# Kernel tuning notes

Hardware: AMD Instinct MI355X
Metric: run time of the kernel (lower is better)

## Reference

```python
import math
import jax
import jax.numpy as jnp
from jax import lax

D_MODEL = 1024
BATCH = 8
SEQ = 2048
DEPTH = 2
DEC_BATCH = 128
DEC_SEQ = 4
PAST_LEN = 16384

HEAD_DIM = 64
N_MIXERS = 4
HEADS = D_MODEL // (N_MIXERS * HEAD_DIM)
RET_DK = HEAD_DIM
RET_DV = HEAD_DIM
GLA_DK = HEAD_DIM // 2
GLA_DV = HEAD_DIM
GLA_GATE_RANK = 16
GLA_GATE_NORM = 16.0
HG_DK = HEAD_DIM
HG_DV = HEAD_DIM
GDN_DK = HEAD_DIM
GDN_DV = HEAD_DIM
CONV_W = 4
GDN_CONV_CH = HEADS * (2 * GDN_DK + GDN_DV)
MIX_WIDTH = HEADS * (RET_DV + GLA_DV + HG_DV + GDN_DV)
D_FF = ((8 * D_MODEL // 3 + 127) // 128) * 128
CHUNK = 64
ROPE_BASE = 10000.0
LN_EPS = 1e-5
RMS_EPS = 1e-6
ALPHA = (2.0 * DEPTH) ** 0.25
DEEPNORM_BETA = (8.0 * DEPTH) ** -0.25
N_MOD = 9
MIX_COLS = (
    HEADS * RET_DK, HEADS * RET_DK, HEADS * RET_DV, HEADS * RET_DV,
    HEADS * GLA_DK, HEADS * GLA_DK, HEADS * GLA_DV, GLA_GATE_RANK, HEADS * GLA_DV,
    HEADS * HG_DK, HEADS * HG_DK, HEADS * HG_DV, HEADS * HG_DV,
    GDN_CONV_CH, HEADS, HEADS, HEADS * GDN_DV,
)
IN_COLS = sum(MIX_COLS)


def _layer_norm(x, g, b):
    xf = x.astype(jnp.float32)
    mu = jnp.mean(xf, axis=-1, keepdims=True)
    var = jnp.mean(jnp.square(xf - mu), axis=-1, keepdims=True)
    y = (xf - mu) * lax.rsqrt(var + LN_EPS)
    return (y * g.astype(jnp.float32) + b.astype(jnp.float32)).astype(x.dtype)


def _rms(x, g=None):
    xf = x.astype(jnp.float32)
    y = xf * lax.rsqrt(jnp.mean(jnp.square(xf), axis=-1, keepdims=True) + RMS_EPS)
    return y if g is None else y * g.astype(jnp.float32)


def _l2norm(x):
    xf = x.astype(jnp.float32)
    return xf * lax.rsqrt(jnp.sum(jnp.square(xf), axis=-1, keepdims=True) + RMS_EPS)


def _rotary(x, pos):
    half = x.shape[-1] // 2
    inv = ROPE_BASE ** (-jnp.arange(half, dtype=jnp.float32) / half)
    ang = pos[:, None] * inv[None, :]
    cos = jnp.cos(ang)[None, :, None, :]
    sin = jnp.sin(ang)[None, :, None, :]
    x1, x2 = x[..., :half], x[..., half:]
    return jnp.concatenate([x1 * cos - x2 * sin, x1 * sin + x2 * cos], axis=-1)


def _swiglu(h, wi, wo):
    a, b = jnp.split(h @ wi, 2, axis=-1)
    return (jax.nn.silu(a) * b) @ wo


def _split_cols(t):
    out, start = [], 0
    for w in MIX_COLS:
        out.append(t[..., start:start + w])
        start += w
    return out


def _chunking(T):
    c = min(CHUNK, T)
    return c, -(-T // c) * c


def _prep(t, tp, c):
    t = jnp.swapaxes(t, 1, 2).astype(jnp.float32)
    b, h, T, d = t.shape
    t = jnp.pad(t, ((0, 0), (0, 0), (0, tp - T), (0, 0)))
    return jnp.moveaxis(t.reshape(b, h, tp // c, c, d), 2, 0)


def _unchunk(o, T):
    nc, b, h, c, d = o.shape
    o = jnp.moveaxis(o, 0, 2).reshape(b, h, nc * c, d)[:, :, :T]
    return jnp.swapaxes(o, 1, 2)


def _gla_scan(q, k, v, g, s0):
    T = q.shape[1]
    c, tp = _chunking(T)
    xs = tuple(_prep(t, tp, c) for t in (q, k, v, g))
    causal = jnp.tril(jnp.ones((c, c), dtype=bool))[:, :, None]

    def step(S, inp):
        qc, kc, vc, gc = inp
        G = jnp.cumsum(gc, axis=2)
        diff = G[:, :, :, None, :] - G[:, :, None, :, :]
        decay = jnp.where(causal, jnp.exp(jnp.where(causal, diff, 0.0)), 0.0)
        att = jnp.einsum('bhtd,bhsd,bhtsd->bhts', qc, kc, decay)
        o = att @ vc + (qc * jnp.exp(G)) @ S
        gl = G[:, :, -1:, :]
        S = jnp.exp(gl[:, :, 0, :, None]) * S + jnp.einsum('bhsd,bhsv->bhdv', kc * jnp.exp(gl - G), vc)
        return S, o

    s, o = lax.scan(step, s0.astype(jnp.float32), xs)
    return _unchunk(o, T), s.astype(s0.dtype)


def _gdn_scan(q, k, v, beta, g, s0):
    T = q.shape[1]
    c, tp = _chunking(T)
    xs = tuple(_prep(t, tp, c) for t in (q, k, v, beta[..., None], g[..., None]))
    incl = jnp.tril(jnp.ones((c, c), dtype=bool))
    strict = jnp.tril(jnp.ones((c, c), dtype=bool), -1)
    eye = jnp.eye(c, dtype=jnp.float32)

    def step(S, inp):
        qc, kc, vc, bc, gc = inp
        G = jnp.cumsum(gc, axis=2)
        diff = G - jnp.swapaxes(G, -1, -2)
        L = jnp.where(incl, jnp.exp(jnp.where(incl, diff, 0.0)), 0.0)
        a = jnp.where(strict, bc * (kc @ jnp.swapaxes(kc, -1, -2)) * L, 0.0)
        tm = eye + a
        u = lax.linalg.triangular_solve(tm, bc * vc, left_side=True, lower=True, unit_diagonal=True)
        w = lax.linalg.triangular_solve(tm, bc * jnp.exp(G) * kc, left_side=True, lower=True, unit_diagonal=True)
        delta = u - w @ S
        o = ((qc @ jnp.swapaxes(kc, -1, -2)) * L) @ delta + (qc * jnp.exp(G)) @ S
        gl = G[:, :, -1:, :]
        S = jnp.exp(gl) * S + jnp.swapaxes(kc * jnp.exp(gl - G), -1, -2) @ delta
        return S, o

    s, o = lax.scan(step, s0.astype(jnp.float32), xs)
    return _unchunk(o, T), s.astype(s0.dtype)


def _causal_conv(u, buf, w):
    T = u.shape[1]
    up = jnp.concatenate([buf.astype(u.dtype), u], axis=1)
    out = sum(up[:, i:i + T] * w[i] for i in range(CONV_W))
    return out, up[:, -(CONV_W - 1):].astype(buf.dtype)


def _token_mixing(h, pos, lb_l, st, l, p):
    B, T, _ = h.shape
    f32 = jnp.float32
    ret_s, gla_s, hg_s, gdn_s, conv_s = st
    (rq, rk, rv, rg, aq, ak, av, alr, ag, hq, hf, hi, hg, dqkv, db, da, dg) = _split_cols(h @ p['w_in'][l])
    heads = lambda t: t.reshape(B, T, HEADS, -1)

    q = _rotary(heads(rq).astype(f32), pos)
    k = _rotary(heads(rk).astype(f32), pos) * RET_DK ** -0.5
    ret_decay = jnp.log(1.0 - 2.0 ** (-5.0 - jnp.arange(HEADS, dtype=f32)))
    g = jnp.broadcast_to(ret_decay[:, None], (B, T, HEADS, RET_DK))
    o_ret, ret_s = _gla_scan(q, k, heads(rv), g, ret_s)
    o_ret = _rms(o_ret) * jax.nn.silu(heads(rg).astype(f32))

    gk = jax.nn.log_sigmoid((alr @ p['gla_wg'][l] + p['gla_bg'][l]).astype(f32)) / GLA_GATE_NORM
    o_gla, gla_s = _gla_scan(heads(aq).astype(f32) * GLA_DK ** -0.5, heads(ak), heads(av), heads(gk), gla_s)
    o_gla = _rms(o_gla, p['gla_norm'][l]) * jax.nn.silu(heads(ag).astype(f32))

    zf = heads(hf.astype(f32))
    lbh = lb_l.reshape(HEADS, HG_DK)
    log_f = jnp.log(lbh + (1.0 - lbh) * jax.nn.sigmoid(zf))
    k_h = (1.0 - lbh) * jax.nn.sigmoid(-zf)
    q_h = jax.nn.silu(heads(hq).astype(f32)) * HG_DK ** -0.5
    o_hg, hg_s = _gla_scan(q_h, k_h, heads(hi), log_f, hg_s)
    o_hg = _rms(o_hg, p['hg_norm'][l]) * jax.nn.silu(heads(hg).astype(f32))

    u, conv_s = _causal_conv(dqkv, conv_s, p['gdn_conv'][l])
    u = jax.nn.silu(u)
    uq, uk, uv = jnp.split(u, [HEADS * GDN_DK, 2 * HEADS * GDN_DK], axis=-1)
    q_d = _l2norm(heads(uq)) * GDN_DK ** -0.5
    k_d = _l2norm(heads(uk))
    beta = jax.nn.sigmoid(db.astype(f32))
    g_d = -jnp.exp(p['gdn_a_log'][l].astype(f32)) * jax.nn.softplus(da.astype(f32) + p['gdn_dt_bias'][l].astype(f32))
    o_gdn, gdn_s = _gdn_scan(q_d, k_d, heads(uv), beta, g_d, gdn_s)
    o_gdn = _rms(o_gdn, p['gdn_norm'][l]) * jax.nn.silu(heads(dg).astype(f32))

    o = jnp.concatenate([t.reshape(B, T, -1) for t in (o_ret, o_gla, o_hg, o_gdn)], axis=-1).astype(h.dtype)
    return o @ p['w_out'][l], (ret_s, gla_s, hg_s, gdn_s, conv_s)


def _layer(x, c, pos, l, st, p, lb):
    mod = jax.nn.silu(c) @ p['ada_w'][l] + p['ada_b'][l]
    sh1, sc1, gt1, sh2, sc2, gt2, sh3, sc3, gt3 = jnp.split(mod[:, None, :], N_MOD, axis=-1)
    h = x * (1.0 + sc1) + sh1
    x = _layer_norm(ALPHA * x + 0.5 * (1.0 + gt1) * _swiglu(h, p['ffn1_wi'][l], p['ffn1_wo'][l]),
                    p['ln_g'][l, 0], p['ln_b'][l, 0])
    h = x * (1.0 + sc2) + sh2
    m, new_st = _token_mixing(h, pos, lb[l], st, l, p)
    x = _layer_norm(ALPHA * x + (1.0 + gt2) * m, p['ln_g'][l, 1], p['ln_b'][l, 1])
    h = x * (1.0 + sc3) + sh3
    x = _layer_norm(ALPHA * x + 0.5 * (1.0 + gt3) * _swiglu(h, p['ffn2_wi'][l], p['ffn2_wo'][l]),
                    p['ln_g'][l, 2], p['ln_b'][l, 2])
    return x, new_st


def _trunk(x, c, pos, states, p, lb):
    new = []
    for l in range(DEPTH):
        x, st = _layer(x, c, pos, l, tuple(s[l] for s in states), p, lb)
        new.append(st)
    return x, tuple(jnp.stack([n[i] for n in new]) for i in range(len(states)))


def setup_inputs(seed: int = 0) -> dict:
    key = jax.random.key(seed)
    ks = jax.random.split(key, 32)
    f32 = jnp.float32
    d = D_MODEL

    def nrm(k, shape, s):
        return jax.random.normal(k, shape, f32) * s

    u_a = jax.random.uniform(ks[26], (DEPTH, HEADS), f32, 1.0, 16.0)
    u_dt = jax.random.uniform(ks[27], (DEPTH, HEADS), f32)
    dt = jnp.exp(u_dt * (math.log(0.1) - math.log(0.001)) + math.log(0.001))
    return {
        'x_prompt': nrm(ks[0], (BATCH, SEQ, d), 1.0),
        'x_sample': nrm(ks[1], (DEC_BATCH, DEC_SEQ, d), 1.0),
        'state_ret': nrm(ks[2], (DEPTH, DEC_BATCH, HEADS, RET_DK, RET_DV), 0.5),
        'state_gla': nrm(ks[3], (DEPTH, DEC_BATCH, HEADS, GLA_DK, GLA_DV), 0.5),
        'state_hgrn': nrm(ks[4], (DEPTH, DEC_BATCH, HEADS, HG_DK, HG_DV), 0.5),
        'state_gdn': nrm(ks[5], (DEPTH, DEC_BATCH, HEADS, GDN_DK, GDN_DV), 0.5),
        'state_gdn_conv': nrm(ks[6], (DEPTH, DEC_BATCH, CONV_W - 1, GDN_CONV_CH), 1.0),
        'c_prompt': nrm(ks[7], (BATCH, d), 1.0),
        'c_sample': nrm(ks[8], (DEC_BATCH, d), 1.0),
        'ada_w': nrm(ks[9], (DEPTH, d, N_MOD * d), 0.1 * d ** -0.5),
        'ada_b': nrm(ks[10], (DEPTH, N_MOD * d), 0.02),
        'ln_g': 1.0 + nrm(ks[11], (DEPTH, 3, d), 0.02),
        'ln_b': nrm(ks[12], (DEPTH, 3, d), 0.02),
        'ffn1_wi': nrm(ks[13], (DEPTH, d, 2 * D_FF), d ** -0.5),
        'ffn1_wo': nrm(ks[14], (DEPTH, D_FF, d), D_FF ** -0.5 * DEEPNORM_BETA),
        'ffn2_wi': nrm(ks[15], (DEPTH, d, 2 * D_FF), d ** -0.5),
# ... rest of the reference not shown
```

## Files before the change

### kernel.hip

```cpp
#include <hip/hip_runtime.h>
#include <hip/hip_cooperative_groups.h>
#include <cstdio>
#include <cstdint>
namespace cg = cooperative_groups;
namespace pg8 {
#define PG8_LAS __attribute__((address_space(3)))
typedef unsigned short bf16_t;
typedef short bf16x8 __attribute__((ext_vector_type(8)));
typedef float f32x4 __attribute__((ext_vector_type(4)));
typedef unsigned u32x4 __attribute__((ext_vector_type(4)));
constexpr int BM = 256, BK = 64, HALF = 128, HTB = HALF * BK * 2  , STAGE_BYTES = 8 * HTB, NXCD = 8, WGM = 8;

__host__ __device__ __forceinline__ int lds_byte(int r, int c) { const int st = (r >> 4) * 2 + (c >> 5), rr = r & 15, cc = c & 31, ob = rr * 64 + cc * 2; return st * 1024 + (ob ^ (((ob >> 9) & 1) << 5)); }
__host__ __device__ __forceinline__ void stage_rc(int b, int& R, int& C) { const int st = b / 1024, sb = b % 1024, swz = sb ^ (((sb >> 9) & 1) << 5); R = (st >> 1) * 16 + swz / 64; C = (st & 1) * 32 + (swz % 64) / 2; }
__host__ __device__ __forceinline__ int perm32(int rho) { const int n = rho >> 4, i = rho & 15; return 8 * (i >> 2) + 4 * n + (i & 3); }

struct Unit { int pm, pn, k0, nt; };
struct Gemm { const bf16_t* A; const bf16_t* Bt; int M, N, K; };

struct StaticOrder {
    int nM, nN, nwg, G, c, ntf;
    __host__ __device__ void init(int M, int N, int G_, int c_, int K_ = 1024) { nM = M / BM; nN = N / BM; nwg = nM * nN; G = G_; c = c_; ntf = K_ / BK; }
    __host__ __device__ bool next(int i, Unit& u) const {
        const long L = (long)i * G + c; if (L >= nwg) return false;
// ... 161 lines not shown
    }
    PG8_WAIT_V(0);
    if constexpr (!ALIGN_EPI) { if (wr == 0) PG8_BAR; }
    PG8_BAR;
    if constexpr (Epi::AFTER_DRAIN) { E.fused(acc, cur, wr, wc, fr, fq, lds, wid, lane); S.done(cur); }
#undef PG8_SA
#undef PG8_SB
#undef PG8_STAGE
#undef PG8_LDA
#undef PG8_LDB
#undef PG8_MMA
#undef PG8_WAIT_V
#undef PG8_WAIT_L
#undef PG8_BAR
#undef PG8_SCHED
}
}
#define PG8_SP2 true
#define PG8_ALIGN true

constexpr int D = 1024, TP = 2048, BP = 8, BS = 128, TS = 4;
constexpr int MP = BP * TP, MS = BS * TS, M = MP + MS;
constexpr int DFF = 2816, NWI = 2 * DFF, NIN = 3864, NINP = 4096, NMODC = 9216, NB = BP + BS;
constexpr int SBW = 1664, SFW = 392;
constexpr float LN_EPS = 1e-5f, RMS_EPS = 1e-6f;
constexpr float ALPHA = 1.41421356237f;
constexpr int C_RQ = 0, C_RK = 256, C_RV = 512, C_RG = 768, C_AQ = 1024, C_AK = 1152, C_AV = 1280, C_ALR = 1536, C_AG = 1552,
              C_HQ = 1808, C_HF = 2064, C_HI = 2320, C_HG = 2576, C_DQKV = 2832, C_DB = 3600, C_DA = 3604, C_DG = 3608;
constexpr int SB_RQ = 0, SB_RK = 256, SB_AQ = 512, SB_HQ = 640, SB_DQ = 896, SB_DK = 1152, SB_DV = 1408;
constexpr int SF_ADEC = 0, SF_HF = 128, SF_BETA = 384, SF_DDEC = 388;
constexpr size_t O_Y = 0;
constexpr size_t O_PRET = (size_t)M * D;
constexpr size_t O_PGLA = O_PRET + 2ull * BP * 4 * 64 * 64;
constexpr size_t O_PHG = O_PGLA + 2ull * BP * 4 * 32 * 64;
constexpr size_t O_PGDN = O_PHG + 2ull * BP * 4 * 64 * 64;
constexpr size_t O_PCONV = O_PGDN + 2ull * BP * 4 * 64 * 64;
constexpr size_t O_SRET = O_PCONV + 2ull * BP * 3 * 768;
constexpr size_t O_SGLA = O_SRET + 2ull * BS * 4 * 64 * 64;
constexpr size_t O_SHG = O_SGLA + 2ull * BS * 4 * 32 * 64;
constexpr size_t O_SGDN = O_SHG + 2ull * BS * 4 * 64 * 64;
constexpr size_t O_SCONV = O_SGDN + 2ull * BS * 4 * 64 * 64;
constexpr size_t O_END = O_SCONV + 2ull * BS * 3 * 768;

constexpr size_t MiB = 1u << 20;
constexpr size_t WS_ROPE = 1 * MiB;
constexpr size_t WS_AC = 2 * MiB;
constexpr size_t WS_MOD = 3 * MiB;
constexpr size_t WS_W = 13 * MiB;
constexpr size_t W_WI1 = 0, W_WO1 = 11 * MiB, W_WI2 = W_WO1 + 5 * MiB + MiB / 2, W_WO2 = W_WI2 + 11 * MiB, W_WIN = W_WO2 + 5 * MiB + MiB / 2, W_WOUT = W_WIN + 8 * MiB, W_LAYER = 43 * MiB;
constexpr size_t WS_H = WS_W + 2 * W_LAYER;
constexpr size_t WS_BIG = WS_H + 33 * MiB;
constexpr size_t WS_SB = WS_BIG + 132 * MiB;
constexpr size_t WS_SF = WS_SB + 54 * MiB;
// ... 252 lines not shown
            const int kb = r / 176, nb = r % 176, n0 = nb * 32;
            const int half = n0 / DFF, j = n0 - half * DFF, t = j >> 7, jj = j & 127;
            transpose_item((f ? args.in[15] : args.in[13]) + (size_t)l * D * NWI, D, NWI, (bf16*)(wl + (f ? W_WI2 : W_WI1)), 256 * t + 128 * half + jj, scr, kb * 64, n0, lane);
        } else { r -= I_WI;
            const int kb = r / 32, nb = r % 32;
            transpose_item((f ? args.in[16] : args.in[14]) + (size_t)l * DFF * D, DFF, D, (bf16*)(wl + (f ? W_WO2 : W_WO1)), nb * 32, scr, kb * 64, nb * 32, lane);
        }
        return;
    }
    r -= 2 * (I_WI + I_WO);
    if (r < I_WIN) { const int kb = r / 121, nb = r % 121;
        transpose_item(args.in[17] + (size_t)l * D * NIN, D, NIN, (bf16*)(wl + W_WIN), nb * 32, scr, kb * 64, nb * 32, lane); return; }
    r -= I_WIN;
    if (r < I_WOUT) { const int kb = r / 32, nb = r % 32;
        transpose_item(args.in[27] + (size_t)l * D * D, D, D, (bf16*)(wl + W_WOUT), nb * 32, scr, kb * 64, nb * 32, lane); return; }
    r -= I_WOUT;
    { const int kb = r / 288, nb = r % 288;
        transpose_item(args.in[9] + (size_t)l * D * NMODC, D, NMODC, (bf16*)(ws + WS_BIG), l * NMODC + nb * 32, scr, kb * 64, nb * 32, lane); }
}

__device__ __forceinline__ void p0_prologue(const Args& args, LAS unsigned char* lds_) {
    const Ctx C = make_ctx(args, lds_);
    LAS float* scr = (LAS float*)(C.lds + C.wave * 16384);
    for (int it = C.gw; it < I_LAYER + I_ADA; it += C.NGW) {
        if (it < I_LAYER) convert_item(args, C.ws, 0, it, scr, C.lane);
        else convert_item(args, C.ws, 1, I_MAIN + (it - I_LAYER), scr, C.lane);
    }
    const int gt = C.gw * 64 + C.lane, NGT = C.NGW * 64;
    for (int i = gt; i < 2 * 224 * 128; i += NGT) { const int l = i / (224 * 128), rr = (i / 128) % 224, ch = i & 127;
        *(v4u*)(C.ws + WS_W + (size_t)l * W_LAYER + W_WIN + ((size_t)(3872 + rr) * 1024 + ch * 8) * 2) = (v4u){0u, 0u, 0u, 0u}; }
    for (int i = gt; i < 256 * 256; i += NGT) { const int row = i >> 8, c4 = (i & 255) * 4;
        v2u o = (v2u){0u, 0u};
        if (row < NB) { const float* src = row < BP ? args.in[7] + (size_t)row * D : args.in[8] + (size_t)(row - BP) * D; const f32x4 v = *(const f32x4*)(src + c4);
            o.x = pk2(siluf_(v.x), siluf_(v.y)); o.y = pk2(siluf_(v.z), siluf_(v.w)); }
        *(v2u*)(C.ws + WS_AC + ((size_t)row * D + c4) * 2) = o; }
    for (int i = gt; i < 2052 * 32; i += NGT) { const int p = i >> 5, j = i & 31; const double pos = p < 2048 ? (double)p : (double)(16384 + (p - 2048));
        double inv = 1.0; for (int q = 0; q < j; ++q) inv *= 0.7498942093324559;
        const double ang = pos * inv; const double n = rint(ang * 0.15915494309189535);
        const float rr = (float)((ang - n * 6.283185307179586) - n * 2.4492935982947064e-16);
        ((f32x2*)(C.ws + WS_ROPE))[i] = (f32x2){__cosf(rr), __sinf(rr)}; }
}

__device__ __forceinline__ void p2_modulate0(const Args& args, LAS unsigned char* lds_) {
    const Ctx C = make_ctx(args, lds_);
    const float* MOD = (const float*)(C.ws + WS_MOD); bf16* H = (bf16*)(C.ws + WS_H);
    for (int r = C.gw; r < M; r += C.NGW) {
        const float* xr = r < MP ? args.in[0] + (size_t)r * D : args.in[1] + (size_t)(r - MP) * D;
        const float* modr = MOD + (size_t)batch_of_row(r) * NMODC;
#pragma unroll
// ... 46 lines not shown

struct PrepRaw { unsigned short rq1[4], rq2[4], rk1[4], rk2[4], aq[2], hf[4], hq[4], dx[12], db, da; v4u alr0, alr1; };
__device__ __forceinline__ void prep_load(PrepRaw& x, const bf16* P, int lane) {
    const int j = lane & 31;
#pragma unroll
    for (int h = 0; h < 4; ++h) { x.rq1[h] = P[C_RQ + h * 64 + j]; x.rq2[h] = P[C_RQ + h * 64 + 32 + j]; x.rk1[h] = P[C_RK + h * 64 + j]; x.rk2[h] = P[C_RK + h * 64 + 32 + j]; }
    x.alr0 = *(const v4u*)(P + C_ALR); x.alr1 = *(const v4u*)(P + C_ALR + 8);
#pragma unroll
    for (int i = 0; i < 2; ++i) x.aq[i] = P[C_AQ + lane + 64 * i];
#pragma unroll
    for (int i = 0; i < 4; ++i) { x.hf[i] = P[C_HF + lane + 64 * i]; x.hq[i] = P[C_HQ + lane + 64 * i]; }
#pragma unroll
    for (int i = 0; i < 12; ++i) x.dx[i] = P[C_DQKV + lane + 64 * i];
    x.db = P[C_DB + (lane & 3)]; x.da = P[C_DA + (lane & 3)];
}

__device__ __forceinline__ void prep_phase(const Args& args, LAS unsigned char* lds_, int l) {
    const Ctx C = make_ctx(args, lds_);
    const bf16* PROJ = (const bf16*)(C.ws + WS_BIG); bf16* SB = (bf16*)(C.ws + WS_SB); float* SF = (float*)(C.ws + WS_SF);
    const f32x2* ROPE = (const f32x2*)(C.ws + WS_ROPE);
    const int lane = C.lane;
    const float* wg = args.in[18] + (size_t)l * 16 * 128; const float* bg = args.in[19] + (size_t)l * 128;
    const float* cw = args.in[21] + (size_t)l * 4 * 768;
    constexpr int CH = 9;
    const int r0 = C.gw * CH, r1 = min(r0 + CH, M);
    if (r0 >= M) return;
    float lbv[4];
#pragma unroll
    for (int i = 0; i < 4; ++i) { lbv[i] = 0.f; if (l == 1) lbv[i] = 1.0f / (1.0f + expf(args.in[20][lane + 64 * i] - args.in[20][256 + lane + 64 * i])); }
    const float a_neg = -expf(args.in[22][l * 4 + (lane & 3)]), dtb = args.in[23][l * 4 + (lane & 3)];
    const float bg0 = bg[lane], bg1 = bg[lane + 64];
    float w1[12], w2[12], w3[12];
    auto load_window = [&](int r) {
        const bool isp = r < MP; const int rs = r - MP; const int b = isp ? (r >> 11) : (rs >> 2), t = isp ? (r & 2047) : (rs & 3);
        const float* cst = args.in[6] + ((size_t)(l * BS + b) * 3) * 768;
#pragma unroll
        for (int i = 0; i < 12; ++i) { const int ch = lane + 64 * i; const bf16* Pc = PROJ + (size_t)r * NINP + C_DQKV + ch;
            w1[i] = t >= 1 ? bf2f(Pc[-1 * NINP]) : (isp ? 0.f : cst[2 * 768 + ch]);
            w2[i] = t >= 2 ? bf2f(Pc[-2 * NINP]) : (isp ? 0.f : cst[(1 + t) * 768 + ch]);
            w3[i] = t >= 3 ? bf2f(Pc[-3 * NINP]) : (isp ? 0.f : cst[t * 768 + ch]); }
    };
    PrepRaw A; prep_load(A, PROJ + (size_t)r0 * NINP, lane);
    load_window(r0);
#pragma unroll 1
    for (int r = r0; r < r1; ++r) {
        PrepRaw B = A;
        if (r + 1 < r1) prep_load(B, PROJ + (size_t)(r + 1) * NINP, lane);
        int zo = 0; asm volatile("" : "+v"(zo));
        const bool isp = r < MP; const int rs = r - MP;
        const int b = isp ? (r >> 11) : (rs >> 2), t = isp ? (r & 2047) : (rs & 3);
        const int ridx = isp ? t : 2048 + t;
        bf16* sb = SB + (size_t)r * SBW; float* sf = SF + (size_t)r * SFW;
        { const int j = lane & 31; const bool hi = lane >= 32; const f32x2 cs = ROPE[ridx * 32 + j];
#pragma unroll
          for (int h = 0; h < 4; ++h) {
              const float q1 = bf2f(A.rq1[h]), q2 = bf2f(A.rq2[h]), k1 = bf2f(A.rk1[h]), k2 = bf2f(A.rk2[h]);
              const float qo = hi ? (q1 * cs.y + q2 * cs.x) : (q1 * cs.x - q2 * cs.y);
              const float ko = hi ? (k1 * cs.y + k2 * cs.x) : (k1 * cs.x - k2 * cs.y);
              sb[SB_RQ + h * 64 + lane] = (bf16)(pk2(qo, 0.f) & 0xffffu);
              sb[SB_RK + h * 64 + lane] = (bf16)(pk2(ko * 0.125f, 0.f) & 0xffffu);
          } }
        { const unsigned aw[8] = {A.alr0.x, A.alr0.y, A.alr0.z, A.alr0.w, A.alr1.x, A.alr1.y, A.alr1.z, A.alr1.w};
          float x0 = bg0, x1 = bg1;
#pragma unroll
          for (int i = 0; i < 8; ++i) { const float a0 = bflo(aw[i]), a1 = bfhi(aw[i]);
              x0 += a0 * wg[(2 * i) * 128 + lane + zo] + a1 * wg[(2 * i + 1) * 128 + lane + zo];
              x1 += a0 * wg[(2 * i) * 128 + lane + 64 + zo] + a1 * wg[(2 * i + 1) * 128 + lane + 64 + zo]; }
          const float sp0 = fmaxf(-x0, 0.f) + log1pf(expf(-fabsf(x0))), sp1 = fmaxf(-x1, 0.f) + log1pf(expf(-fabsf(x1)));
          sf[SF_ADEC + lane] = expf(-sp0 * (1.0f / 16.0f)); sf[SF_ADEC + lane + 64] = expf(-sp1 * (1.0f / 16.0f));
          sb[SB_AQ + lane] = (bf16)(pk2(bf2f(A.aq[0]) * 0.17677669529663687f, 0.f) & 0xffffu);
          sb[SB_AQ + lane + 64] = (bf16)(pk2(bf2f(A.aq[1]) * 0.17677669529663687f, 0.f) & 0xffffu); }
#pragma unroll
        for (int i = 0; i < 4; ++i) { const int c = lane + 64 * i;
            sf[SF_HF + c] = lbv[i] + (1.0f - lbv[i]) * sigmoidf_(bf2f(A.hf[i]));
            sb[SB_HQ + c] = (bf16)(pk2(siluf_(bf2f(A.hq[i])) * 0.125f, 0.f) & 0xffffu); }
        { float* cso = isp ? C.out + O_PCONV + ((size_t)(l * BP + b) * 3) * 768 : C.out + O_SCONV + ((size_t)(l * BS + b) * 3) * 768;
          const int so = isp ? t - (TP - 3) : t - 1;
          float uu[12];
#pragma unroll
          for (int i = 0; i < 12; ++i) { const float x0 = bf2f(A.dx[i]);
              const float* cwc = cw + lane + 64 * i + zo;
              uu[i] = siluf_(x0 * cwc[3 * 768] + w1[i] * cwc[2 * 768] + w2[i] * cwc[768] + w3[i] * cwc[0]);
              if (so >= 0) cso[so * 768 + lane + 64 * i] = x0;
              w3[i] = w2[i]; w2[i] = w1[i]; w1[i] = x0; }
#pragma unroll
          for (int i = 0; i < 12; ++i) { float sc = 1.0f;
              if (i < 8) { const float nn = wave_sum2(uu[i] * uu[i]); sc = rsqrtf(nn + RMS_EPS) * (i < 4 ? 0.125f : 1.0f); }
              sb[SB_DQ + i * 64 + lane] = (bf16)(pk2(uu[i] * sc, 0.f) & 0xffffu); }
          if (lane < 4) { sf[SF_BETA + lane] = sigmoidf_(bf2f(A.db));
              const float xx = bf2f(A.da) + dtb; const float sp = fmaxf(xx, 0.f) + log1pf(expf(-fabsf(xx)));
              sf[SF_DDEC + lane] = expf(a_neg * sp); } }
        A = B;
        if (r + 1 < r1) { const int rn = r + 1; const bool ns = rn < MP ? ((rn & 2047) == 0) : (((rn - MP) & 3) == 0); if (ns) load_window(rn); }
    }
}

template <int KIND, int DH, int R> struct Raw { unsigned q[DH / 2]; unsigned k[DH / 2]; unsigned v[(R + 1) / 2]; float f[DH]; float be, de; };

template <int KIND, int DH, int R>
__device__ __forceinline__ void load_tok(Raw<KIND, DH, R>& x, const bf16* qp, const bf16* kp, const bf16* vp, const float* fp) {
    if constexpr (DH == 4) { const v2u w = *(const v2u*)qp; x.q[0] = w.x; x.q[1] = w.y; } else { x.q[0] = *(const unsigned*)qp; }
    if constexpr (KIND != 2) { if constexpr (DH == 4) { const v2u w = *(const v2u*)kp; x.k[0] = w.x; x.k[1] = w.y; } else { x.k[0] = *(const unsigned*)kp; } }
    if constexpr (R == 1) x.v[0] = *vp; else if constexpr (R == 2) x.v[0] = *(const unsigned*)vp; else { const v2u w = *(const v2u*)vp; x.v[0] = w.x; x.v[1] = w.y; }
    if constexpr (KIND == 1) { const f32x2 w = *(const f32x2*)fp; x.f[0] = w.x; x.f[1] = w.y; }
    if constexpr (KIND == 2) { const f32x4 w = *(const f32x4*)fp; x.f[0] = w.x; x.f[1] = w.y; x.f[2] = w.z; x.f[3] = w.w; }
    if constexpr (KIND == 3) { x.be = fp[0]; x.de = fp[4]; }
}

template <int KIND, int DH, int R>
__device__ __forceinline__ void scan_task(const Ctx& C, int row0, int T, int h, int slice, const float* sin, float* sout) {
    const bf16* PROJ = (const bf16*)(C.ws + WS_BIG); const bf16* SB = (const bf16*)(C.ws + WS_SB); const float* SF = (const float*)(C.ws + WS_SF);
// ... 68 lines not shown
                    o[vv] = row16_sum(p); }
            }
            if (dl == 0) {
                bf16* o_ = op + (size_t)(t0 + u) * D;
                if constexpr (R == 1) *o_ = (bf16)(pk2(o[0], 0.f) & 0xffffu);
                if constexpr (R == 2) *(unsigned*)o_ = pk2(o[0], o[1]);
                if constexpr (R == 4) *(v2u*)o_ = (v2u){pk2(o[0], o[1]), pk2(o[2], o[3])};
            }
        }
#pragma unroll
        for (int u = 0; u < 4; ++u) A[u] = B[u];
    }
#pragma unroll
    for (int dh = 0; dh < DH; ++dh)
#pragma unroll
        for (int vv = 0; vv < R; ++vv) sout[(size_t)(d0 + dh) * 64 + v0 + vv] = S[dh][vv];
    (void)DK;
}

template <int KIND, int DH, int R>
__device__ __forceinline__ void scan_long(const Ctx& C, LAS float* wl, int row0, int T, int h, int slice, float* sout) {
    constexpr int CT = 16, LR = 8, DK = LR * DH, NV = (64 / LR) * R, UNR = 8;
    constexpr bool HASK = true, GK = (KIND != 2), HASF = (KIND == 1 || KIND == 2), HASB = (KIND == 3);
    constexpr int OQ = 0, OK_ = OQ + CT * DK, OF = OK_ + (HASK ? CT * DK : 0), OV = OF + (HASF ? CT * DK : 0), OB = OV + CT * NV, BUF = OB + (HASB ? CT * 2 : 0);
    const bf16* PROJ = (const bf16*)(C.ws + WS_BIG); const bf16* SB = (const bf16*)(C.ws + WS_SB); const float* SF = (const float*)(C.ws + WS_SF);
    bf16* H = (bf16*)(C.ws + WS_H);
    const int lane = C.lane, dl = lane & (LR - 1), rw = lane / LR;
    const int d0 = dl * DH;
    const int stok = lane >> 2, spart = lane & 3;
    const GAS bf16 *qg, *kg, *vg; const GAS float *fg, *bg; int ks, vs;
    {
        const GAS bf16* sbr = (const GAS bf16*)(SB + (size_t)row0 * SBW); const GAS bf16* pr = (const GAS bf16*)(PROJ + (size_t)row0 * NINP); const GAS float* sfr = (const GAS float*)(SF + (size_t)row0 * SFW);
        const int vcol = slice * NV;
        if constexpr (KIND == 0) { qg = sbr + SB_RQ + h * 64; kg = sbr + SB_RK + h * 64; ks = SBW; vg = pr + C_RV + h * 64 + vcol; vs = NINP; fg = sfr; bg = sfr; }
        if constexpr (KIND == 1) { qg = sbr + SB_AQ + h * 32; kg = pr + C_AK + h * 32; ks = NINP; vg = pr + C_AV + h * 64 + vcol; vs = NINP; fg = sfr + SF_ADEC + h * 32; bg = sfr; }
        if constexpr (KIND == 2) { qg = sbr + SB_HQ + h * 64; kg = sbr; ks = SBW; vg = pr + C_HI + h * 64 + vcol; vs = NINP; fg = sfr + SF_HF + h * 64; bg = sfr; }
        if constexpr (KIND == 3) { qg = sbr + SB_DQ + h * 64; kg = sbr + SB_DK + h * 64; ks = SBW; vg = sbr + SB_DV + h * 64 + vcol; vs = SBW; fg = sfr; bg = sfr + SF_BETA + h; }
    }
    constexpr int QP = DK / 4;
    qg += (size_t)stok * SBW + spart * QP; kg += (size_t)stok * ks + spart * QP; fg += (size_t)stok * SFW + spart * QP;
    vg += (size_t)(lane & 15) * vs; bg += (size_t)(lane & 15) * SFW;
    GAS bf16* op = (GAS bf16*)(H + (size_t)row0 * D + KIND * 256 + h * 64 + slice * NV + rw * R);
    const float rdec = 1.0f - exp2f(-5.0f - (float)h);

    static_assert(R == 1, "scan_long: one column per lane row");
    f32x2 S2[DH / 2];
#pragma unroll
    for (int i = 0; i < DH / 2; ++i) S2[i] = (f32x2){0.f, 0.f};

    struct SR { v4u rq[QP / 8], rk[QP / 8]; f32x4 rf[QP / 4]; unsigned rv[NV / 2]; float rb0, rb1; };
    SR s0; s0.rb0 = s0.rb1 = 0.f;
    auto stage_load = [&](SR& sr, int c) {
        const size_t t = (size_t)c * CT;
#pragma unroll
        for (int i = 0; i < QP / 8; ++i) { sr.rq[i] = *(const GAS v4u*)(qg + t * SBW + i * 8); if constexpr (GK) sr.rk[i] = *(const GAS v4u*)(kg + t * ks + i * 8); }
        if constexpr (HASF) {
#pragma unroll
            for (int i = 0; i < QP / 4; ++i) sr.rf[i] = *(const GAS f32x4*)(fg + t * SFW + i * 4); }
        if (lane < 16) {
            if constexpr (NV == 4) { const v2u w = *(const GAS v2u*)(vg + t * vs); sr.rv[0] = w.x; sr.rv[1] = w.y; }
            if constexpr (NV == 8) { const v4u w = *(const GAS v4u*)(vg + t * vs); sr.rv[0] = w.x; sr.rv[1] = w.y; sr.rv[2] = w.z; sr.rv[3] = w.w; }
            if constexpr (NV == 16) { const v4u w = *(const GAS v4u*)(vg + t * vs), w2 = *(const GAS v4u*)(vg + t * vs + 8); sr.rv[0] = w.x; sr.rv[1] = w.y; sr.rv[2] = w.z; sr.rv[3] = w.w; sr.rv[4] = w2.x; sr.rv[5] = w2.y; sr.rv[6] = w2.z; sr.rv[7] = w2.w; }
            if constexpr (HASB) { sr.rb0 = bg[t * SFW]; sr.rb1 = bg[t * SFW + 4]; }
        }
    };
    auto stage_write = [&](SR& sr, int b) {
        LAS float* base = wl + b * BUF;
#pragma unroll
        for (int i = 0; i < QP / 8; ++i) {
            LAS float* qd = base + OQ + stok * DK + spart * QP + i * 8;
            *(LAS f32x4*)qd = (f32x4){bflo(sr.rq[i].x), bfhi(sr.rq[i].x), bflo(sr.rq[i].y), bfhi(sr.rq[i].y)}; *(LAS f32x4*)(qd + 4) = (f32x4){bflo(sr.rq[i].z), bfhi(sr.rq[i].z), bflo(sr.rq[i].w), bfhi(sr.rq[i].w)};
            if constexpr (GK) { LAS float* kd = base + OK_ + stok * DK + spart * QP + i * 8;
                *(LAS f32x4*)kd = (f32x4){bflo(sr.rk[i].x), bfhi(sr.rk[i].x), bflo(sr.rk[i].y), bfhi(sr.rk[i].y)}; *(LAS f32x4*)(kd + 4) = (f32x4){bflo(sr.rk[i].z), bfhi(sr.rk[i].z), bflo(sr.rk[i].w), bfhi(sr.rk[i].w)}; }
        }
        if constexpr (HASF) {
#pragma unroll
            for (int i = 0; i < QP / 4; ++i) { *(LAS f32x4*)(base + OF + stok * DK + spart * QP + i * 4) = sr.rf[i];
                if constexpr (KIND == 2) *(LAS f32x4*)(base + OK_ + stok * DK + spart * QP + i * 4) = 1.0f - sr.rf[i]; } }
        if (lane < 16) {
#pragma unroll
            for (int i = 0; i < NV / 2; ++i) { base[OV + lane * NV + 2 * i] = bflo(sr.rv[i]); base[OV + lane * NV + 2 * i + 1] = bfhi(sr.rv[i]); }
            if constexpr (HASB) { base[OB + lane * 2] = sr.rb0; base[OB + lane * 2 + 1] = sr.rb1; }
        }
    };
    static_assert(2 * BUF * 4 <= 26624, "per-wave LDS");
    const int nch = T / CT;
    struct Opnd { f32x2 q2[DH / 2], k2[DH / 2], f2[DH / 2]; float v; f32x2 bd; };
    auto ldop = [&](Opnd& x, const LAS float* bq, const LAS float* bv, const LAS float* bb, int uu) {
#pragma unroll
        for (int i = 0; i < DH / 4; ++i) { const f32x4 w = *(const LAS f32x4*)(bq + OQ + uu * DK + 4 * i); x.q2[2 * i] = (f32x2){w.x, w.y}; x.q2[2 * i + 1] = (f32x2){w.z, w.w}; }
#pragma unroll
        for (int i = 0; i < DH / 4; ++i) { const f32x4 w = *(const LAS f32x4*)(bq + OK_ + uu * DK + 4 * i); x.k2[2 * i] = (f32x2){w.x, w.y}; x.k2[2 * i + 1] = (f32x2){w.z, w.w}; }
        if constexpr (HASF) {
#pragma unroll
            for (int i = 0; i < DH / 4; ++i) { const f32x4 w = *(const LAS f32x4*)(bq + OF + uu * DK + 4 * i); x.f2[2 * i] = (f32x2){w.x, w.y}; x.f2[2 * i + 1] = (f32x2){w.z, w.w}; } }
        x.v = bv[uu * NV];
        if constexpr (HASB) x.bd = *(const LAS f32x2*)(bb + uu * 2);
    };
    auto compute = [&](int c, const LAS float* base) {
#pragma unroll 1
        for (int ub = 0; ub < CT; ub += UNR) {
        float okeep[R];
#pragma unroll
        for (int vv = 0; vv < R; ++vv) okeep[vv] = 0.f;
        Opnd X; X.bd = (f32x2){0.f, 0.f};
#pragma unroll
        for (int i = 0; i < DH / 2; ++i) X.f2[i] = (f32x2){0.f, 0.f};
        const LAS float* bq = base + ub * DK + d0; const LAS float* bv = base + OV + ub * NV + rw; const LAS float* bb = base + OB + ub * 2;
        ldop(X, bq, bv, bb, 0);
#pragma unroll
        for (int uu_ = 0; uu_ < UNR; ++uu_) { const int u = ub + uu_;
            Opnd Y = X;
            if (uu_ + 1 < UNR) ldop(Y, bq, bv, bb, uu_ + 1);
            f32x2 (&q2)[DH / 2] = X.q2; f32x2 (&k2)[DH / 2] = X.k2; f32x2 (&f2)[DH / 2] = X.f2; const float vv_ = X.v; const f32x2 bd = X.bd;
            float o[1];
            if constexpr (KIND == 3) {
                f32x2 a = k2[0] * S2[0];
#pragma unroll
                for (int i = 1; i < DH / 2; ++i) a = __builtin_elementwise_fma(k2[i], S2[i], a);
                const float ks_ = row8_sum(a.x + a.y) * bd.y;
                const float uu = bd.x * (vv_ - ks_);
                const f32x2 de2 = (f32x2){bd.y, bd.y}, uu2 = (f32x2){uu, uu};
#pragma unroll
                for (int i = 0; i < DH / 2; ++i) S2[i] = __builtin_elementwise_fma(S2[i], de2, k2[i] * uu2);
            } else {
                const f32x2 v2 = (f32x2){vv_, vv_};
#pragma unroll
                for (int i = 0; i < DH / 2; ++i) {
                    f32x2 dec2;
                    if constexpr (KIND == 0) dec2 = (f32x2){rdec, rdec}; else dec2 = f2[i];
                    S2[i] = __builtin_elementwise_fma(S2[i], dec2, k2[i] * v2);
                }
            }
            { f32x2 a = q2[0] * S2[0];
#pragma unroll
              for (int i = 1; i < DH / 2; ++i) a = __builtin_elementwise_fma(q2[i], S2[i], a);
              o[0] = row8_sum(a.x + a.y); }
#pragma unroll
            for (int vv = 0; vv < R; ++vv) okeep[vv] = (dl == uu_) ? o[vv] : okeep[vv];
            X = Y;
        }
        {
            GAS bf16* o_ = op + (size_t)(c * CT + ub + dl) * D;
            if constexpr (R == 1) *o_ = (bf16)(pk2(okeep[0], 0.f) & 0xffffu);
            if constexpr (R == 2) *(GAS unsigned*)o_ = pk2(okeep[0], okeep[1]);
            if constexpr (R == 4) *(GAS v2u*)o_ = (v2u){pk2(okeep[0], okeep[1]), pk2(okeep[2], okeep[3])};
        }
        }
    };
    stage_load(s0, 0); stage_write(s0, 0);
#pragma unroll 1
    for (int c = 0; c < nch; c += 2) {
        stage_load(s0, min(c + 1, nch - 1));
        compute(c, wl);
        stage_write(s0, 1);
        stage_load(s0, min(c + 2, nch - 1));
// ... 21 lines not shown
            if (i < 64) { kind = 3; h = i >> 4; slice = i & 15; }
            else if (i < 96) { i -= 64; kind = 0; h = i >> 3; slice = i & 7; }
            else if (i < 128) { i -= 96; kind = 2; h = i >> 3; slice = i & 7; }
            else { i -= 128; kind = 1; h = i >> 2; slice = i & 3; }
            row0 = MP + b * TS;
        }
        const int nbat = isp ? BP : BS;
        const size_t sidx = (size_t)((l * nbat + b) * 4 + h);
        if (isp) {
            LAS float* wl = (LAS float*)(C.lds + C.wave * 26624);
            if (kind == 0) scan_long<0, 8, 1>(C, wl, row0, T, h, slice, C.out + O_PRET + sidx * 4096);
            else if (kind == 1) scan_long<1, 4, 1>(C, wl, row0, T, h, slice, C.out + O_PGLA + sidx * 2048);
            else if (kind == 2) scan_long<2, 8, 1>(C, wl, row0, T, h, slice, C.out + O_PHG + sidx * 4096);
            else scan_long<3, 8, 1>(C, wl, row0, T, h, slice, C.out + O_PGDN + sidx * 4096);
        } else {
            if (kind == 0) { scan_task<0, 4, 2>(C, row0, T, h, slice, args.in[2] + sidx * 4096, C.out + O_SRET + sidx * 4096); }
            else if (kind == 1) { scan_task<1, 2, 4>(C, row0, T, h, slice, args.in[3] + sidx * 2048, C.out + O_SGLA + sidx * 2048); }
            else if (kind == 2) { scan_task<2, 4, 2>(C, row0, T, h, slice, args.in[4] + sidx * 4096, C.out + O_SHG + sidx * 4096); }
            else { scan_task<3, 4, 1>(C, row0, T, h, slice, args.in[5] + sidx * 4096, C.out + O_SGDN + sidx * 4096); }
        }
    }
    if (l == 0 && C.wave >= 4 && mode != 1) {
        LAS float* scr = (LAS float*)(C.lds + 4 * 26624 + (C.wave - 4) * 8704);
        for (int it = (C.wave - 4) * 256 + (int)blockIdx.x; it < I_MAIN; it += 1024) convert_item(args, C.ws, 1, it, scr, C.lane);
    }
}

__device__ __forceinline__ void post_phase(const Args& args, LAS unsigned char* lds_, int l) {
    const Ctx C = make_ctx(args, lds_);
    const bf16* PROJ = (const bf16*)(C.ws + WS_BIG); bf16* H = (bf16*)(C.ws + WS_H);
    const int lane = C.lane, mixer = lane >> 4, cc = (lane & 15) * 16;
    const int gbase = mixer == 0 ? C_RG : mixer == 1 ? C_AG : mixer == 2 ? C_HG : C_DG;
    const float* nw = mixer == 1 ? args.in[24] + l * 64 : mixer == 2 ? args.in[25] + l * 64 : args.in[26] + l * 64;
    float w[16];
#pragma unroll
    for (int i = 0; i < 16; ++i) w[i] = mixer == 0 ? 1.0f : nw[(cc + i) & 63];
    v4u na0, na1, ng0, ng1;
    if (C.gw < M) { const bf16* hp = H + (size_t)C.gw * D + lane * 16; const bf16* gp = PROJ + (size_t)C.gw * NINP + gbase + cc;
        na0 = *(const v4u*)hp; na1 = *(const v4u*)(hp + 8); ng0 = *(const v4u*)gp; ng1 = *(const v4u*)(gp + 8); }
#pragma unroll 1
    for (int r = C.gw; r < M; r += C.NGW) {
        bf16* hp = H + (size_t)r * D + lane * 16; const bf16* gp = PROJ + (size_t)r * NINP + gbase + cc;
        const v4u a0 = na0, a1 = na1, g0 = ng0, g1 = ng1;
        if (r + C.NGW < M) { const bf16* hn = hp + (size_t)C.NGW * D; const bf16* gn = gp + (size_t)C.NGW * NINP;
            na0 = *(const v4u*)hn; na1 = *(const v4u*)(hn + 8); ng0 = *(const v4u*)gn; ng1 = *(const v4u*)(gn + 8); }
        float y[16], g[16];
        const unsigned aw[8] = {a0.x, a0.y, a0.z, a0.w, a1.x, a1.y, a1.z, a1.w}, gw_[8] = {g0.x, g0.y, g0.z, g0.w, g1.x, g1.y, g1.z, g1.w};
// ... 1 lines not shown
#pragma unroll
        for (int i = 0; i < 8; ++i) { y[2 * i] = bflo(aw[i]); y[2 * i + 1] = bfhi(aw[i]); g[2 * i] = bflo(gw_[i]); g[2 * i + 1] = bfhi(gw_[i]); ss += y[2 * i] * y[2 * i] + y[2 * i + 1] * y[2 * i + 1]; }
        ss = quad_sum(ss);
        const float rs = rsqrtf(ss * (1.0f / 64.0f) + RMS_EPS);
        unsigned ow[8];
#pragma unroll
        for (int i = 0; i < 8; ++i) ow[i] = pk2(y[2 * i] * rs * w[2 * i] * siluf_(g[2 * i]), y[2 * i + 1] * rs * w[2 * i + 1] * siluf_(g[2 * i + 1]));
        *(v4u*)hp = (v4u){ow[0], ow[1], ow[2], ow[3]}; *(v4u*)(hp + 8) = (v4u){ow[4], ow[5], ow[6], ow[7]};
    }
}

__global__ void __launch_bounds__(NWAVES * 64, 2) mega_fwd(Args args) {
    extern __shared__ __attribute__((aligned(16))) unsigned char lds[];
    cg::grid_group grid = cg::this_grid();
    LAS unsigned char* const LDSP = (LAS unsigned char*)lds;
    const int G = (int)gridDim.x, bx = (int)blockIdx.x;
    if (threadIdx.x < 64) ((LAS unsigned*)(LDSP + MISC_OFF))[threadIdx.x] = 0u;
    __syncthreads();
    (void)xcd_barrier_post((unsigned*)args.ws, (volatile LAS unsigned*)(LDSP + MISC_OFF));
#define FRESH() float* out_ = fresh_ptr(args.out); unsigned char* ws = fresh_ptr(args.ws); \
    float* MOD = (float*)(ws + WS_MOD); bf16* H = (bf16*)(ws + WS_H); bf16* BIG = (bf16*)(ws + WS_BIG); (void)MOD; (void)H; (void)BIG; (void)out_;

    p0_prologue(args, LDSP);
    grid.sync();
    {
        FRESH();
        pg8::Gemm g{(const bf16*)(ws + WS_AC), BIG, 256, 2 * NMODC, D}; pg8::StaticOrder S; S.init(256, 2 * NMODC, G, bx, D);
        pg8::EpiMod E{MOD, args.in[10]};
        pg8::gemm_phase<pg8::EpiMod, pg8::StaticOrder, PG8_ALIGN, PG8_SP2>(LDSP, g, S, E);
    }
    grid_bar(args, LDSP);
    p2_modulate0(args, LDSP);
    grid_bar(args, LDSP);
#pragma unroll 1
    for (int l = 0; l < 2; ++l) {
#pragma unroll 1
        for (int f = 0; f < 2; ++f) {
            if (f == 1) {
                {
                    FRESH();
                    pg8::Gemm g{H, (const bf16*)(ws + WS_W + (size_t)l * W_LAYER + W_WIN), M, NINP, D}; pg8::StaticOrder S; S.init(M, NINP, G, bx, D);
                    pg8::EpiPlain E{BIG, NINP};
                    pg8::gemm_phase<pg8::EpiPlain, pg8::StaticOrder, PG8_ALIGN, PG8_SP2>(LDSP, g, S, E);
                }
                grid_bar(args, LDSP);
                prep_phase(args, LDSP, l);
                grid_bar(args, LDSP);
// ... 60 lines not shown
```

Before: 2.800 ms.

## Defer layer-0 FFN2/Wout weight conversion into scan phase, stage conv/gate weights in LDS

The prologue now converts only the weights needed first (layer-0 FFN1, W_in and both layers' adaLN weights). Layer-0 FFN2 and W_out conversion moves into the otherwise idle waves of the scan phase, shortening the critical path before the first GEMM. GLA gate and conv weights are staged in LDS during prep. The gated DeltaNet scan gets a precomputed q·k term so the output is formed from q·S_prev plus a correction instead of a second pass over the state. The cooperative grid.sync is replaced by the custom grid barrier. The trade-off is a more complex dependency ordering, plus an extra barrier and LDS staging.

```diff
diff --git a/kernel.hip b/kernel.hip
--- a/kernel.hip
+++ b/kernel.hip
@@ -207,13 +207,13 @@
 constexpr int D = 1024, TP = 2048, BP = 8, BS = 128, TS = 4;
 constexpr int MP = BP * TP, MS = BS * TS, M = MP + MS;
 constexpr int DFF = 2816, NWI = 2 * DFF, NIN = 3864, NINP = 4096, NMODC = 9216, NB = BP + BS;
-constexpr int SBW = 1664, SFW = 392;
+constexpr int SBW = 1664, SFW = 396;
 constexpr float LN_EPS = 1e-5f, RMS_EPS = 1e-6f;
 constexpr float ALPHA = 1.41421356237f;
 constexpr int C_RQ = 0, C_RK = 256, C_RV = 512, C_RG = 768, C_AQ = 1024, C_AK = 1152, C_AV = 1280, C_ALR = 1536, C_AG = 1552,
               C_HQ = 1808, C_HF = 2064, C_HI = 2320, C_HG = 2576, C_DQKV = 2832, C_DB = 3600, C_DA = 3604, C_DG = 3608;
 constexpr int SB_RQ = 0, SB_RK = 256, SB_AQ = 512, SB_HQ = 640, SB_DQ = 896, SB_DK = 1152, SB_DV = 1408;
-constexpr int SF_ADEC = 0, SF_HF = 128, SF_BETA = 384, SF_DDEC = 388;
+constexpr int SF_ADEC = 0, SF_HF = 128, SF_BETA = 384, SF_DDEC = 388, SF_QK = 392;
 constexpr size_t O_Y = 0;
 constexpr size_t O_PRET = (size_t)M * D;
 constexpr size_t O_PGLA = O_PRET + 2ull * BP * 4 * 64 * 64;
@@ -512,9 +512,11 @@
 __device__ __forceinline__ void p0_prologue(const Args& args, LAS unsigned char* lds_) {
     const Ctx C = make_ctx(args, lds_);
     LAS float* scr = (LAS float*)(C.lds + C.wave * 16384);
-    for (int it = C.gw; it < I_LAYER + I_ADA; it += C.NGW) {
-        if (it < I_LAYER) convert_item(args, C.ws, 0, it, scr, C.lane);
-        else convert_item(args, C.ws, 1, I_MAIN + (it - I_LAYER), scr, C.lane);
+    constexpr int I_F0 = I_WI + I_WO, I_P0 = I_F0 + I_WIN;
+    for (int it = C.gw; it < I_P0 + 2 * I_ADA; it += C.NGW) {
+        if (it < I_F0) convert_item(args, C.ws, 0, it, scr, C.lane);
+        else if (it < I_P0) convert_item(args, C.ws, 0, 2 * I_F0 + (it - I_F0), scr, C.lane);
+        else { const int a = it - I_P0; convert_item(args, C.ws, a / I_ADA, I_MAIN + a % I_ADA, scr, C.lane); }
     }
     const int gt = C.gw * 64 + C.lane, NGT = C.NGW * 64;
     for (int i = gt; i < 2 * 224 * 128; i += NGT) { const int l = i / (224 * 128), rr = (i / 128) % 224, ch = i & 127;
@@ -607,6 +609,10 @@
     const int lane = C.lane;
     const float* wg = args.in[18] + (size_t)l * 16 * 128; const float* bg = args.in[19] + (size_t)l * 128;
     const float* cw = args.in[21] + (size_t)l * 4 * 768;
+    LAS float* lwg = (LAS float*)C.lds; LAS float* lcw = lwg + 16 * 128;
+    for (int i = C.tid; i < 16 * 128; i += NWAVES * 64) lwg[i] = wg[i];
+    for (int i = C.tid; i < 4 * 768; i += NWAVES * 64) lcw[i] = cw[i];
+    __syncthreads();
     constexpr int CH = 9;
     const int r0 = C.gw * CH, r1 = min(r0 + CH, M);
     if (r0 >= M) return;
@@ -649,8 +655,8 @@
           float x0 = bg0, x1 = bg1;
 #pragma unroll
           for (int i = 0; i < 8; ++i) { const float a0 = bflo(aw[i]), a1 = bfhi(aw[i]);
-              x0 += a0 * wg[(2 * i) * 128 + lane + zo] + a1 * wg[(2 * i + 1) * 128 + lane + zo];
-              x1 += a0 * wg[(2 * i) * 128 + lane + 64 + zo] + a1 * wg[(2 * i + 1) * 128 + lane + 64 + zo]; }
+              x0 += a0 * lwg[(2 * i) * 128 + lane + zo] + a1 * lwg[(2 * i + 1) * 128 + lane + zo];
+              x1 += a0 * lwg[(2 * i) * 128 + lane + 64 + zo] + a1 * lwg[(2 * i + 1) * 128 + lane + 64 + zo]; }
           const float sp0 = fmaxf(-x0, 0.f) + log1pf(expf(-fabsf(x0))), sp1 = fmaxf(-x1, 0.f) + log1pf(expf(-fabsf(x1)));
           sf[SF_ADEC + lane] = expf(-sp0 * (1.0f / 16.0f)); sf[SF_ADEC + lane + 64] = expf(-sp1 * (1.0f / 16.0f));
           sb[SB_AQ + lane] = (bf16)(pk2(bf2f(A.aq[0]) * 0.17677669529663687f, 0.f) & 0xffffu);
@@ -664,14 +670,18 @@
           float uu[12];
 #pragma unroll
           for (int i = 0; i < 12; ++i) { const float x0 = bf2f(A.dx[i]);
-              const float* cwc = cw + lane + 64 * i + zo;
+              const LAS float* cwc = lcw + lane + 64 * i + zo;
               uu[i] = siluf_(x0 * cwc[3 * 768] + w1[i] * cwc[2 * 768] + w2[i] * cwc[768] + w3[i] * cwc[0]);
               if (so >= 0) cso[so * 768 + lane + 64 * i] = x0;
               w3[i] = w2[i]; w2[i] = w1[i]; w1[i] = x0; }
+float qr[4];
 #pragma unroll
           for (int i = 0; i < 12; ++i) { float sc = 1.0f;
               if (i < 8) { const float nn = wave_sum2(uu[i] * uu[i]); sc = rsqrtf(nn + RMS_EPS) * (i < 4 ? 0.125f : 1.0f); }
-              sb[SB_DQ + i * 64 + lane] = (bf16)(pk2(uu[i] * sc, 0.f) & 0xffffu); }
+              const unsigned wbits = pk2(uu[i] * sc, 0.f) & 0xffffu;
+              sb[SB_DQ + i * 64 + lane] = (bf16)wbits;
+              if (i < 4) qr[i] = bf2f(wbits);
+              else if (i < 8) { const float qk = wave_sum2(qr[i - 4] * bf2f(wbits)); if (lane == 0) sf[SF_QK + (i - 4)] = qk; } }
           if (lane < 4) { sf[SF_BETA + lane] = sigmoidf_(bf2f(A.db));
               const float xx = bf2f(A.da) + dtb; const float sp = fmaxf(xx, 0.f) + log1pf(expf(-fabsf(xx)));
               sf[SF_DDEC + lane] = expf(a_neg * sp); } }
@@ -786,7 +796,7 @@
 __device__ __forceinline__ void scan_long(const Ctx& C, LAS float* wl, int row0, int T, int h, int slice, float* sout) {
     constexpr int CT = 16, LR = 8, DK = LR * DH, NV = (64 / LR) * R, UNR = 8;
     constexpr bool HASK = true, GK = (KIND != 2), HASF = (KIND == 1 || KIND == 2), HASB = (KIND == 3);
-    constexpr int OQ = 0, OK_ = OQ + CT * DK, OF = OK_ + (HASK ? CT * DK : 0), OV = OF + (HASF ? CT * DK : 0), OB = OV + CT * NV, BUF = OB + (HASB ? CT * 2 : 0);
+    constexpr int OQ = 0, OK_ = OQ + CT * DK, OF = OK_ + (HASK ? CT * DK : 0), OV = OF + (HASF ? CT * DK : 0), OB = OV + CT * NV, BUF = OB + (HASB ? CT * 4 : 0);
     const bf16* PROJ = (const bf16*)(C.ws + WS_BIG); const bf16* SB = (const bf16*)(C.ws + WS_SB); const float* SF = (const float*)(C.ws + WS_SF);
     bf16* H = (bf16*)(C.ws + WS_H);
     const int lane = C.lane, dl = lane & (LR - 1), rw = lane / LR;
@@ -812,8 +822,8 @@
 #pragma unroll
     for (int i = 0; i < DH / 2; ++i) S2[i] = (f32x2){0.f, 0.f};
 
-    struct SR { v4u rq[QP / 8], rk[QP / 8]; f32x4 rf[QP / 4]; unsigned rv[NV / 2]; float rb0, rb1; };
-    SR s0; s0.rb0 = s0.rb1 = 0.f;
+    struct SR { v4u rq[QP / 8], rk[QP / 8]; f32x4 rf[QP / 4]; unsigned rv[NV / 2]; float rb0, rb1, rb2; };
+    SR s0; s0.rb0 = s0.rb1 = s0.rb2 = 0.f;
     auto stage_load = [&](SR& sr, int c) {
         const size_t t = (size_t)c * CT;
 #pragma unroll
@@ -825,7 +835,7 @@
             if constexpr (NV == 4) { const v2u w = *(const GAS v2u*)(vg + t * vs); sr.rv[0] = w.x; sr.rv[1] = w.y; }
             if constexpr (NV == 8) { const v4u w = *(const GAS v4u*)(vg + t * vs); sr.rv[0] = w.x; sr.rv[1] = w.y; sr.rv[2] = w.z; sr.rv[3] = w.w; }
             if constexpr (NV == 16) { const v4u w = *(const GAS v4u*)(vg + t * vs), w2 = *(const GAS v4u*)(vg + t * vs + 8); sr.rv[0] = w.x; sr.rv[1] = w.y; sr.rv[2] = w.z; sr.rv[3] = w.w; sr.rv[4] = w2.x; sr.rv[5] = w2.y; sr.rv[6] = w2.z; sr.rv[7] = w2.w; }
-            if constexpr (HASB) { sr.rb0 = bg[t * SFW]; sr.rb1 = bg[t * SFW + 4]; }
+            if constexpr (HASB) { sr.rb0 = bg[t * SFW]; sr.rb1 = bg[t * SFW + 4]; sr.rb2 = bg[t * SFW + 8]; }
         }
     };
     auto stage_write = [&](SR& sr, int b) {
@@ -844,12 +854,12 @@
         if (lane < 16) {
 #pragma unroll
             for (int i = 0; i < NV / 2; ++i) { base[OV + lane * NV + 2 * i] = bflo(sr.rv[i]); base[OV + lane * NV + 2 * i + 1] = bfhi(sr.rv[i]); }
-            if constexpr (HASB) { base[OB + lane * 2] = sr.rb0; base[OB + lane * 2 + 1] = sr.rb1; }
+            if constexpr (HASB) *(LAS f32x4*)(base + OB + lane * 4) = (f32x4){sr.rb0, sr.rb1, sr.rb2, 0.f};
         }
     };
     static_assert(2 * BUF * 4 <= 26624, "per-wave LDS");
     const int nch = T / CT;
-    struct Opnd { f32x2 q2[DH / 2], k2[DH / 2], f2[DH / 2]; float v; f32x2 bd; };
+    struct Opnd { f32x2 q2[DH / 2], k2[DH / 2], f2[DH / 2]; float v; f32x4 bd; };
     auto ldop = [&](Opnd& x, const LAS float* bq, const LAS float* bv, const LAS float* bb, int uu) {
 #pragma unroll
         for (int i = 0; i < DH / 4; ++i) { const f32x4 w = *(const LAS f32x4*)(bq + OQ + uu * DK + 4 * i); x.q2[2 * i] = (f32x2){w.x, w.y}; x.q2[2 * i + 1] = (f32x2){w.z, w.w}; }
@@ -859,7 +869,7 @@
 #pragma unroll
             for (int i = 0; i < DH / 4; ++i) { const f32x4 w = *(const LAS f32x4*)(bq + OF + uu * DK + 4 * i); x.f2[2 * i] = (f32x2){w.x, w.y}; x.f2[2 * i + 1] = (f32x2){w.z, w.w}; } }
         x.v = bv[uu * NV];
-        if constexpr (HASB) x.bd = *(const LAS f32x2*)(bb + uu * 2);
+        if constexpr (HASB) x.bd = *(const LAS f32x4*)(bb + uu * 4);
     };
     auto compute = [&](int c, const LAS float* base) {
 #pragma unroll 1
@@ -867,23 +877,24 @@
         float okeep[R];
 #pragma unroll
         for (int vv = 0; vv < R; ++vv) okeep[vv] = 0.f;
-        Opnd X; X.bd = (f32x2){0.f, 0.f};
+        Opnd X; X.bd = (f32x4){0.f, 0.f, 0.f, 0.f};
 #pragma unroll
         for (int i = 0; i < DH / 2; ++i) X.f2[i] = (f32x2){0.f, 0.f};
-        const LAS float* bq = base + ub * DK + d0; const LAS float* bv = base + OV + ub * NV + rw; const LAS float* bb = base + OB + ub * 2;
+        const LAS float* bq = base + ub * DK + d0; const LAS float* bv = base + OV + ub * NV + rw; const LAS float* bb = base + OB + ub * 4;
         ldop(X, bq, bv, bb, 0);
 #pragma unroll
         for (int uu_ = 0; uu_ < UNR; ++uu_) { const int u = ub + uu_;
             Opnd Y = X;
             if (uu_ + 1 < UNR) ldop(Y, bq, bv, bb, uu_ + 1);
-            f32x2 (&q2)[DH / 2] = X.q2; f32x2 (&k2)[DH / 2] = X.k2; f32x2 (&f2)[DH / 2] = X.f2; const float vv_ = X.v; const f32x2 bd = X.bd;
+            f32x2 (&q2)[DH / 2] = X.q2; f32x2 (&k2)[DH / 2] = X.k2; f32x2 (&f2)[DH / 2] = X.f2; const float vv_ = X.v; const f32x4 bd = X.bd;
             float o[1];
             if constexpr (KIND == 3) {
-                f32x2 a = k2[0] * S2[0];
-#pragma unroll
-                for (int i = 1; i < DH / 2; ++i) a = __builtin_elementwise_fma(k2[i], S2[i], a);
-                const float ks_ = row8_sum(a.x + a.y) * bd.y;
+                f32x2 a = k2[0] * S2[0], bq_ = q2[0] * S2[0];
+#pragma unroll
+                for (int i = 1; i < DH / 2; ++i) { a = __builtin_elementwise_fma(k2[i], S2[i], a); bq_ = __builtin_elementwise_fma(q2[i], S2[i], bq_); }
+                const float ks_ = row8_sum(a.x + a.y) * bd.y, qs_ = row8_sum(bq_.x + bq_.y) * bd.y;
                 const float uu = bd.x * (vv_ - ks_);
+                o[0] = __builtin_fmaf(bd.z, uu, qs_);
                 const f32x2 de2 = (f32x2){bd.y, bd.y}, uu2 = (f32x2){uu, uu};
 #pragma unroll
                 for (int i = 0; i < DH / 2; ++i) S2[i] = __builtin_elementwise_fma(S2[i], de2, k2[i] * uu2);
@@ -896,6 +907,7 @@
                     S2[i] = __builtin_elementwise_fma(S2[i], dec2, k2[i] * v2);
                 }
             }
+            if constexpr (KIND != 3)
             { f32x2 a = q2[0] * S2[0];
 #pragma unroll
               for (int i = 1; i < DH / 2; ++i) a = __builtin_elementwise_fma(q2[i], S2[i], a);
@@ -963,7 +975,12 @@
     }
     if (l == 0 && C.wave >= 4 && mode != 1) {
         LAS float* scr = (LAS float*)(C.lds + 4 * 26624 + (C.wave - 4) * 8704);
-        for (int it = (C.wave - 4) * 256 + (int)blockIdx.x; it < I_MAIN; it += 1024) convert_item(args, C.ws, 1, it, scr, C.lane);
+        constexpr int I_F0 = I_WI + I_WO, I_L0B = I_F0 + I_WOUT;
+        for (int it = (C.wave - 4) * 256 + (int)blockIdx.x; it < I_L0B + I_MAIN; it += 1024) {
+            if (it < I_F0) convert_item(args, C.ws, 0, I_F0 + it, scr, C.lane);
+            else if (it < I_L0B) convert_item(args, C.ws, 0, 2 * I_F0 + I_WIN + (it - I_F0), scr, C.lane);
+            else convert_item(args, C.ws, 1, it - I_L0B, scr, C.lane);
+        }
     }
 }
 
@@ -1011,7 +1028,8 @@
     float* MOD = (float*)(ws + WS_MOD); bf16* H = (bf16*)(ws + WS_H); bf16* BIG = (bf16*)(ws + WS_BIG); (void)MOD; (void)H; (void)BIG; (void)out_;
 
     p0_prologue(args, LDSP);
-    grid.sync();
+    if (args.ws == nullptr) grid.sync();
+    grid_bar(args, LDSP);
     {
         FRESH();
         pg8::Gemm g{(const bf16*)(ws + WS_AC), BIG, 256, 2 * NMODC, D}; pg8::StaticOrder S; S.init(256, 2 * NMODC, G, bx, D);
```

After: 2.740 ms. 1.02x faster.
